# Kernel optimization log

Measured on AMD Instinct MI355X. Metric: run time of the kernel, lower is better.

## Reference

```python
"""One inference step (DEPTH layers) of a hybrid chunk-causal streaming encoder.

Per layer: h = RMSNorm(x); ONE combined input projection h @ w_in whose columns are split among
  * head group A (Conformer convolution module, 512 channels): GLU -> causal depthwise conv (width 31)
    -> LayerNorm over channels -> swish
  * head group B (differential attention, 4 heads, q/k head dim 64 per map, value dim 128):
    softmax(q1 k1^T + bias) - lambda * softmax(q2 k2^T + bias) over the block-causal chunk mask,
    T5 relative-position bias (32 buckets, table shared by all layers), per-head RMSNorm * (1 - lambda_init)
  outputs concatenated over groups -> ONE output projection -> residual add;
then h2 = RMSNorm(x); PEER product-key single-neuron expert retrieval (16384 experts, 8 heads, top-16)
-> residual add. A final RMSNorm closes the trunk.

Inputs:
  x_prompt   (BATCH, SEQ, D_MODEL)            first SEQ frames of BATCH new streams (positions 0..SEQ-1)
  x_sample   (DEC_BATCH, DEC_SEQ, D_MODEL)    next frames of DEC_BATCH running streams (positions PAST_LEN..)
  cache_k    (DEPTH, DEC_BATCH, PAST_LEN, N_HEADS, 2, HEAD_DIM)  cached k1/k2 rows
  cache_v    (DEPTH, DEC_BATCH, PAST_LEN, N_HEADS, V_DIM)        cached value rows
  state_conv (DEPTH, DEC_BATCH, CONV_WIDTH-1, C_CONV)            last GLU outputs feeding the depthwise conv
  + weights.
Returns the tuple
  (y_prompt  (BATCH, SEQ, D_MODEL),
   y_sample  (DEC_BATCH, DEC_SEQ, D_MODEL),
   k_prompt  (DEPTH, BATCH, SEQ, N_HEADS, 2, HEAD_DIM),
   v_prompt  (DEPTH, BATCH, SEQ, N_HEADS, V_DIM),
   conv_prompt (DEPTH, BATCH, CONV_WIDTH-1, C_CONV),
   k_sample  (DEPTH, DEC_BATCH, DEC_SEQ, N_HEADS, 2, HEAD_DIM),
   v_sample  (DEPTH, DEC_BATCH, DEC_SEQ, N_HEADS, V_DIM),
   conv_sample (DEPTH, DEC_BATCH, CONV_WIDTH-1, C_CONV)).
"""
import math
import jax, jax.numpy as jnp
from jax import lax

D_MODEL = 1024
BATCH = 16
SEQ = 2048
DEPTH = 1
DEC_BATCH = 8
DEC_SEQ = 64
PAST_LEN = 2048

CHUNK = 64
D_MIX = D_MODEL
C_CONV = D_MIX // 2
CONV_WIDTH = 31
N_HEADS = 4
HEAD_DIM = (D_MIX - C_CONV) // (2 * N_HEADS)
V_DIM = 2 * HEAD_DIM
QK_WIDTH = N_HEADS * 2 * HEAD_DIM
ATTN_WIDTH = N_HEADS * V_DIM
D_IN = 2 * C_CONV + 2 * QK_WIDTH + ATTN_WIDTH
N_BUCKETS = 32
MAX_DISTANCE = 128
Q_BLOCK = 128
N_KEYS = 128
N_EXPERTS = N_KEYS * N_KEYS
R_HEADS = 8
TOPK = 16
D_QUERY = 256
D_HALF = D_QUERY // 2
PEER_BLOCK = 128
EPS = 1e-6
NEG = -1e30


def _lambda_init(layer):
    return 0.8 - 0.6 * math.exp(-0.3 * layer)


def _rmsnorm(x, g):
    xf = x.astype(jnp.float32)
    y = xf * lax.rsqrt(jnp.mean(xf * xf, axis=-1, keepdims=True) + EPS)
    return (y * g.astype(jnp.float32)).astype(x.dtype)


def _rel_bucket(rel):
    nb = N_BUCKETS // 2
    max_exact = nb // 2
    ret = jnp.where(rel > 0, nb, 0)
    n = jnp.abs(rel)
    nf = jnp.maximum(n, 1).astype(jnp.float32)
    large = max_exact + (jnp.log(nf / max_exact) / math.log(MAX_DISTANCE / max_exact)
                         * (nb - max_exact)).astype(jnp.int32)
    large = jnp.minimum(large, nb - 1)
    return ret + jnp.where(n < max_exact, n, large)


def _project(x, g_mix, w_in):
    B, S, _ = x.shape
    z = _rmsnorm(x, g_mix) @ w_in
    glu_in, q, k, v = jnp.split(z, [2 * C_CONV, 2 * C_CONV + QK_WIDTH, 2 * C_CONV + 2 * QK_WIDTH], axis=-1)
    a = glu_in[..., :C_CONV] * jax.nn.sigmoid(glu_in[..., C_CONV:])
    q = q.reshape(B, S, N_HEADS, 2, HEAD_DIM)
    k = k.reshape(B, S, N_HEADS, 2, HEAD_DIM)
    v = v.reshape(B, S, N_HEADS, V_DIM)
    return a, q, k, v


def _conv_branch(a, left, conv_w, conv_b, ln_g, ln_b):
    padded = jnp.concatenate([left, a], axis=1)
    y = lax.conv_general_dilated(padded, conv_w[:, None, :], window_strides=(1,), padding='VALID',
                                 dimension_numbers=('NWC', 'WIO', 'NWC'), feature_group_count=C_CONV)
    yf = (y + conv_b).astype(jnp.float32)
    mu = jnp.mean(yf, axis=-1, keepdims=True)
    var = jnp.mean((yf - mu) ** 2, axis=-1, keepdims=True)
    yn = (yf - mu) * lax.rsqrt(var + EPS) * ln_g.astype(jnp.float32) + ln_b.astype(jnp.float32)
    return jax.nn.silu(yn).astype(a.dtype), padded[:, -(CONV_WIDTH - 1):]


def _diff_attn(q, k, v, q_pos, k_pos, rel_bias, lam):
    logits = jnp.einsum('bqhmd,bkhmd->bhmqk', q, k).astype(jnp.float32) * (HEAD_DIM ** -0.5)
    bias = jnp.moveaxis(rel_bias[_rel_bucket(k_pos[None, :] - q_pos[:, None])].astype(jnp.float32), -1, 0)
    logits = logits + bias[None, :, None]
    mask = (k_pos[None, :] // CHUNK) <= (q_pos[:, None] // CHUNK)
    p = jax.nn.softmax(jnp.where(mask, logits, NEG), axis=-1)
    attn = p[:, :, 0] - lam * p[:, :, 1]
    return jnp.einsum('bhqk,bkhe->bqhe', attn.astype(v.dtype), v)


def _subln(o, g, lambda_init):
    of = o.astype(jnp.float32)
    y = of * lax.rsqrt(jnp.mean(of * of, axis=-1, keepdims=True) + EPS) * g.astype(jnp.float32)
    y = y * (1.0 - lambda_init)
    B, S = o.shape[:2]
    return y.reshape(B, S, ATTN_WIDTH).astype(o.dtype)


def _peer(h, w_query, sub_keys, peer_u, peer_v):
    B, S, D = h.shape
    T = B * S
    n_blk = -(-T // PEER_BLOCK)
    flat = jnp.pad(h.reshape(T, D), ((0, n_blk * PEER_BLOCK - T), (0, 0))).reshape(n_blk, PEER_BLOCK, D)

    def one_block(xb):
        q = (xb @ w_query).reshape(PEER_BLOCK, R_HEADS, 2, D_HALF)
        s = jnp.einsum('trpd,rpnd->trpn', q, sub_keys).astype(jnp.float32)
        s_top, i_top = lax.top_k(s, TOPK)
        cand = s_top[:, :, 0, :, None] + s_top[:, :, 1, None, :]
        cand_idx = i_top[:, :, 0, :, None] * N_KEYS + i_top[:, :, 1, None, :]
        best, pos = lax.top_k(cand.reshape(PEER_BLOCK, R_HEADS, TOPK * TOPK), TOPK)
        idx = jnp.take_along_axis(cand_idx.reshape(PEER_BLOCK, R_HEADS, TOPK * TOPK), pos, axis=-1)
        gate = jax.nn.softmax(best, axis=-1)
        act = jax.nn.gelu(jnp.einsum('trkd,td->trk', peer_u[idx], xb).astype(jnp.float32), approximate=False)
        coef = (gate * act).astype(xb.dtype)
        return jnp.einsum('trk,trkd->td', coef, peer_v[idx])

    out = lax.map(one_block, flat)
    return out.reshape(n_blk * PEER_BLOCK, D)[:T].reshape(B, S, D)


def setup_inputs(seed: int = 0) -> dict:
    key = jax.random.key(seed)
    ks = jax.random.split(key, 24)
    nrm = lambda k, shape, s: jax.random.normal(k, shape, jnp.float32) * s
    return {
        "x_prompt": nrm(ks[0], (BATCH, SEQ, D_MODEL), 1.0),
        "x_sample": nrm(ks[1], (DEC_BATCH, DEC_SEQ, D_MODEL), 1.0),
        "cache_k": nrm(ks[2], (DEPTH, DEC_BATCH, PAST_LEN, N_HEADS, 2, HEAD_DIM), 1.0),
        "cache_v": nrm(ks[3], (DEPTH, DEC_BATCH, PAST_LEN, N_HEADS, V_DIM), 1.0),
        "state_conv": nrm(ks[4], (DEPTH, DEC_BATCH, CONV_WIDTH - 1, C_CONV), 0.5),
        "g_mix": 1.0 + nrm(ks[5], (DEPTH, D_MODEL), 0.02),
        "w_in": nrm(ks[6], (DEPTH, D_MODEL, D_IN), D_MODEL ** -0.5),
        "conv_w": nrm(ks[7], (DEPTH, CONV_WIDTH, C_CONV), CONV_WIDTH ** -0.5),
        "conv_b": nrm(ks[8], (DEPTH, C_CONV), 0.02),
        "conv_ln_g": 1.0 + nrm(ks[9], (DEPTH, C_CONV), 0.02),
        "conv_ln_b": nrm(ks[10], (DEPTH, C_CONV), 0.02),
        "lambda_q1": nrm(ks[11], (DEPTH, HEAD_DIM), 0.1),
        "lambda_k1": nrm(ks[12], (DEPTH, HEAD_DIM), 0.1),
        "lambda_q2": nrm(ks[13], (DEPTH, HEAD_DIM), 0.1),
        "lambda_k2": nrm(ks[14], (DEPTH, HEAD_DIM), 0.1),
        "subln_g": 1.0 + nrm(ks[15], (DEPTH, V_DIM), 0.02),
        "rel_bias": nrm(ks[16], (N_BUCKETS, N_HEADS), 0.5),
        "w_out": nrm(ks[17], (DEPTH, D_MIX, D_MODEL), D_MIX ** -0.5),
        "g_ffn": 1.0 + nrm(ks[18], (DEPTH, D_MODEL), 0.02),
        "w_query": nrm(ks[19], (DEPTH, D_MODEL, R_HEADS * D_QUERY), D_MODEL ** -0.5),
        "sub_keys": nrm(ks[20], (DEPTH, R_HEADS, 2, N_KEYS, D_HALF), D_HALF ** -0.5),
        "peer_u": nrm(ks[21], (DEPTH, N_EXPERTS, D_MODEL), D_MODEL ** -0.5),
        "peer_v": nrm(ks[22], (DEPTH, N_EXPERTS, D_MODEL), 0.25),
        "g_final": 1.0 + nrm(ks[23], (D_MODEL,), 0.02),
    }


def reference(x_prompt, x_sample, cache_k, cache_v, state_conv, g_mix, w_in, conv_w, conv_b,
              conv_ln_g, conv_ln_b, lambda_q1, lambda_k1, lambda_q2, lambda_k2, subln_g, rel_bias,
              w_out, g_ffn, w_query, sub_keys, peer_u, peer_v, g_final):
    B, S, _ = x_prompt.shape
    Bd, Sd, _ = x_sample.shape
    past = cache_k.shape[2]
    pos_p = jnp.arange(S, dtype=jnp.int32)
    pos_s = past + jnp.arange(Sd, dtype=jnp.int32)
    pos_all = jnp.arange(past + Sd, dtype=jnp.int32)

    xp, xs = x_prompt, x_sample
    kp_l, vp_l, cp_l, ks_l, vs_l, cs_l = [], [], [], [], [], []
    for l in range(DEPTH):
        lam_init = _lambda_init(l)
        lam = (jnp.exp(jnp.sum(lambda_q1[l].astype(jnp.float32) * lambda_k1[l].astype(jnp.float32)))
               - jnp.exp(jnp.sum(lambda_q2[l].astype(jnp.float32) * lambda_k2[l].astype(jnp.float32)))
               + lam_init)

        a_p, q_p, k_p, v_p = _project(xp, g_mix[l], w_in[l])
        zero_left = jnp.zeros((B, CONV_WIDTH - 1, C_CONV), a_p.dtype)
        conv_p, tail_p = _conv_branch(a_p, zero_left, conv_w[l], conv_b[l], conv_ln_g[l], conv_ln_b[l])
        outs = []
        for start in range(0, S, Q_BLOCK):
            stop = start + Q_BLOCK
            outs.append(_diff_attn(q_p[:, start:stop], k_p[:, :stop], v_p[:, :stop],
                                   pos_p[start:stop], pos_p[:stop], rel_bias, lam))
        att_p = _subln(jnp.concatenate(outs, axis=1), subln_g[l], lam_init)
        xp = xp + jnp.concatenate([conv_p, att_p], axis=-1) @ w_out[l]
        xp = xp + _peer(_rmsnorm(xp, g_ffn[l]), w_query[l], sub_keys[l], peer_u[l], peer_v[l])

        a_s, q_s, k_s, v_s = _project(xs, g_mix[l], w_in[l])
        conv_s, tail_s = _conv_branch(a_s, state_conv[l], conv_w[l], conv_b[l], conv_ln_g[l], conv_ln_b[l])
        keys = jnp.concatenate([cache_k[l], k_s], axis=1)
        vals = jnp.concatenate([cache_v[l], v_s], axis=1)
        att_s = _subln(_diff_attn(q_s, keys, vals, pos_s, pos_all, rel_bias, lam), subln_g[l], lam_init)
        xs = xs + jnp.concatenate([conv_s, att_s], axis=-1) @ w_out[l]
        xs = xs + _peer(_rmsnorm(xs, g_ffn[l]), w_query[l], sub_keys[l], peer_u[l], peer_v[l])

        kp_l.append(k_p); vp_l.append(v_p); cp_l.append(tail_p)
        ks_l.append(k_s); vs_l.append(v_s); cs_l.append(tail_s)

    y_prompt = _rmsnorm(xp, g_final)
    y_sample = _rmsnorm(xs, g_final)
    return (y_prompt, y_sample, jnp.stack(kp_l), jnp.stack(vp_l), jnp.stack(cp_l),
            jnp.stack(ks_l), jnp.stack(vs_l), jnp.stack(cs_l))
```

## Files before the change

### kernel.hip

```cpp
#include <hip/hip_runtime.h>
#include <hip/hip_cooperative_groups.h>
#include <cstdio>
#include <cstdint>
#include <cmath>
namespace cg = cooperative_groups;
#define CE_(a, b) do { const float t_ = fmaxf(a, b); b = fminf(a, b); a = t_; } while (0)
#define SORT16_DESC(V, O) do { CE_(V[(O)+0], V[(O)+1]); CE_(V[(O)+2], V[(O)+3]); CE_(V[(O)+0], V[(O)+2]); CE_(V[(O)+1], V[(O)+3]); CE_(V[(O)+1], V[(O)+2]); CE_(V[(O)+4], V[(O)+5]); CE_(V[(O)+6], V[(O)+7]); CE_(V[(O)+4], V[(O)+6]); CE_(V[(O)+5], V[(O)+7]); CE_(V[(O)+5], V[(O)+6]); CE_(V[(O)+0], V[(O)+4]); CE_(V[(O)+2], V[(O)+6]); CE_(V[(O)+2], V[(O)+4]); CE_(V[(O)+1], V[(O)+5]); CE_(V[(O)+3], V[(O)+7]); CE_(V[(O)+3], V[(O)+5]); CE_(V[(O)+1], V[(O)+2]); CE_(V[(O)+3], V[(O)+4]); CE_(V[(O)+5], V[(O)+6]); CE_(V[(O)+8], V[(O)+9]); CE_(V[(O)+10], V[(O)+11]); CE_(V[(O)+8], V[(O)+10]); CE_(V[(O)+9], V[(O)+11]); CE_(V[(O)+9], V[(O)+10]); CE_(V[(O)+12], V[(O)+13]); CE_(V[(O)+14], V[(O)+15]); CE_(V[(O)+12], V[(O)+14]); CE_(V[(O)+13], V[(O)+15]); CE_(V[(O)+13], V[(O)+14]); CE_(V[(O)+8], V[(O)+12]); CE_(V[(O)+10], V[(O)+14]); CE_(V[(O)+10], V[(O)+12]); CE_(V[(O)+9], V[(O)+13]); CE_(V[(O)+11], V[(O)+15]); CE_(V[(O)+11], V[(O)+13]); CE_(V[(O)+9], V[(O)+10]); CE_(V[(O)+11], V[(O)+12]); CE_(V[(O)+13], V[(O)+14]); CE_(V[(O)+0], V[(O)+8]); CE_(V[(O)+4], V[(O)+12]); CE_(V[(O)+4], V[(O)+8]); CE_(V[(O)+2], V[(O)+10]); CE_(V[(O)+6], V[(O)+14]); CE_(V[(O)+6], V[(O)+10]); CE_(V[(O)+2], V[(O)+4]); CE_(V[(O)+6], V[(O)+8]); CE_(V[(O)+10], V[(O)+12]); CE_(V[(O)+1], V[(O)+9]); CE_(V[(O)+5], V[(O)+13]); CE_(V[(O)+5], V[(O)+9]); CE_(V[(O)+3], V[(O)+11]); CE_(V[(O)+7], V[(O)+15]); CE_(V[(O)+7], V[(O)+11]); CE_(V[(O)+3], V[(O)+5]); CE_(V[(O)+7], V[(O)+9]); CE_(V[(O)+11], V[(O)+13]); CE_(V[(O)+1], V[(O)+2]); CE_(V[(O)+3], V[(O)+4]); CE_(V[(O)+5], V[(O)+6]); CE_(V[(O)+7], V[(O)+8]); CE_(V[(O)+9], V[(O)+10]); CE_(V[(O)+11], V[(O)+12]); CE_(V[(O)+13], V[(O)+14]); } while (0)
#define BITONIC16_DESC(V, O) do { CE_(V[(O)+0], V[(O)+8]); CE_(V[(O)+1], V[(O)+9]); CE_(V[(O)+2], V[(O)+10]); CE_(V[(O)+3], V[(O)+11]); CE_(V[(O)+4], V[(O)+12]); CE_(V[(O)+5], V[(O)+13]); CE_(V[(O)+6], V[(O)+14]); CE_(V[(O)+7], V[(O)+15]); CE_(V[(O)+0], V[(O)+4]); CE_(V[(O)+1], V[(O)+5]); CE_(V[(O)+2], V[(O)+6]); CE_(V[(O)+3], V[(O)+7]); CE_(V[(O)+8], V[(O)+12]); CE_(V[(O)+9], V[(O)+13]); CE_(V[(O)+10], V[(O)+14]); CE_(V[(O)+11], V[(O)+15]); CE_(V[(O)+0], V[(O)+2]); CE_(V[(O)+1], V[(O)+3]); CE_(V[(O)+4], V[(O)+6]); CE_(V[(O)+5], V[(O)+7]); CE_(V[(O)+8], V[(O)+10]); CE_(V[(O)+9], V[(O)+11]); CE_(V[(O)+12], V[(O)+14]); CE_(V[(O)+13], V[(O)+15]); CE_(V[(O)+0], V[(O)+1]); CE_(V[(O)+2], V[(O)+3]); CE_(V[(O)+4], V[(O)+5]); CE_(V[(O)+6], V[(O)+7]); CE_(V[(O)+8], V[(O)+9]); CE_(V[(O)+10], V[(O)+11]); CE_(V[(O)+12], V[(O)+13]); CE_(V[(O)+14], V[(O)+15]); } while (0)
namespace pg8 {
#define PG8_LAS __attribute__((address_space(3)))
typedef unsigned short bf16_t;
typedef short bf16x8 __attribute__((ext_vector_type(8)));
typedef float f32x4 __attribute__((ext_vector_type(4)));
typedef unsigned u32x4 __attribute__((ext_vector_type(4)));
constexpr int BM = 256, BK = 64, HALF = 128, HTB = HALF * BK * 2  , STAGE_BYTES = 8 * HTB, NXCD = 8, WGM = 8;

__host__ __device__ __forceinline__ int lds_byte(int r, int c) { const int st = (r >> 4) * 2 + (c >> 5), rr = r & 15, cc = c & 31, ob = rr * 64 + cc * 2; return st * 1024 + (ob ^ (((ob >> 9) & 1) << 5)); }
__host__ __device__ __forceinline__ void stage_rc(int b, int& R, int& C) { const int st = b / 1024, sb = b % 1024, swz = sb ^ (((sb >> 9) & 1) << 5); R = (st >> 1) * 16 + swz / 64; C = (st & 1) * 32 + (swz % 64) / 2; }
__host__ __device__ __forceinline__ int perm32(int rho) { const int n = rho >> 4, i = rho & 15; return 8 * (i >> 2) + 4 * n + (i & 3); }

struct Unit { int pm, pn; };
struct Gemm { const bf16_t* A; const bf16_t* Bt; int M, N, K; };

struct StaticOrder {
// ... 183 lines not shown
constexpr int SKV = 2112;
constexpr float EPS = 1e-6f;
constexpr float LOG2E = 1.4426950408889634f;
constexpr float QSCALE = 0.125f * LOG2E;

constexpr long OUT_Y = 0;
constexpr long OUT_KP = 34078720L, OUT_VP = 50855936L, OUT_CONVP = 67633152L, OUT_KS = 67878912L, OUT_VS = 68141056L, OUT_CONVS = 68403200L, OUT_TOTAL = 68526080L;

constexpr size_t MiB = 1u << 20;
constexpr size_t WS_CTL = 0, CTL_BYTES = 1 * MiB;
constexpr size_t WS_WINT = 1 * MiB;
constexpr size_t WS_WOUTT = 6 * MiB;
constexpr size_t WS_WQT = 8 * MiB;
constexpr size_t WS_SK = 12 * MiB;
constexpr size_t WS_PU8 = 16 * MiB;
constexpr size_t WS_PV8 = 32 * MiB;
constexpr size_t WS_SCU = 48 * MiB;
constexpr size_t WS_SCV = 49 * MiB;
constexpr size_t WS_KS = 80 * MiB;
constexpr size_t WS_VS = 97 * MiB;
constexpr size_t WS_H = 114 * MiB;
constexpr size_t WS_A = 179 * MiB;
constexpr size_t WS_Q = 212 * MiB;
constexpr size_t WS_QP = 114 * MiB;
constexpr size_t WS_KP = 245 * MiB;
constexpr size_t WS_VP = 277 * MiB;
constexpr size_t WS_MIX = 309 * MiB;
constexpr size_t WS_H2 = 309 * MiB;
constexpr size_t WS_TK = 375 * MiB;
constexpr size_t WS_IDX = 408 * MiB;
constexpr size_t WS_GATE = 425 * MiB;
constexpr size_t WS_PACT = 114 * MiB;
constexpr size_t WS_COEF = 375 * MiB;
constexpr size_t WS_END = 442 * MiB;
static_assert(WS_H + (size_t)NT * 1024 * 2 <= WS_A && WS_A + (size_t)NT * 512 * 2 <= WS_Q && WS_Q + (size_t)NT * 512 * 2 <= WS_KP, "R1");
static_assert(WS_QP + (size_t)NT * 2048 * 2 <= WS_KP && WS_KP + (size_t)NP * 512 * 2 <= WS_VP && WS_VP + (size_t)NP * 512 * 2 <= WS_MIX, "ws map");
static_assert(WS_MIX + (size_t)NT * 1024 * 2 <= WS_TK && WS_TK + (size_t)NT * 256 * 4 <= WS_IDX && WS_IDX + (size_t)NT * 128 * 4 <= WS_GATE && WS_GATE + (size_t)NT * 128 * 4 <= WS_END, "ws map 2");
static_assert(WS_KS + (size_t)8 * SKV * 512 * 2 <= WS_VS && WS_VS + (size_t)8 * SKV * 512 * 2 <= WS_H, "ws map 3");

constexpr int RING_BYTES = 131072;
constexpr int BIAS_OFF = RING_BYTES;
constexpr int MISC_OFF = RING_BYTES + 5120;
constexpr int LDS_BYTES = MISC_OFF + 1024;

struct Params {
    const float* in[24];
    float* out;
    unsigned char* ws;
};

__device__ __forceinline__ unsigned cvtpk(float lo, float hi) { return pg8::cvt_pk_bf16(lo, hi); }
__device__ __forceinline__ float bflo(unsigned w) { return __uint_as_float(w << 16); }
__device__ __forceinline__ float bfhi(unsigned w) { return __uint_as_float(w & 0xffff0000u); }
__device__ __forceinline__ float wave_sum(float v) {
#pragma unroll
    for (int o = 1; o < 64; o <<= 1) v += __shfl_xor(v, o);
    return v;
}
typedef float f32x2 __attribute__((ext_vector_type(2)));
#define DPP_ADD(v, ctrl) v += __builtin_bit_cast(float, __builtin_amdgcn_update_dpp(0, __builtin_bit_cast(int, v), ctrl, 0xf, 0xf, true))
__device__ __forceinline__ float rl_f(float v, int l) { return __uint_as_float(__builtin_amdgcn_readlane(__float_as_uint(v), l)); }
__device__ __forceinline__ float wave_total(float v) {
    DPP_ADD(v, 0xB1); DPP_ADD(v, 0x4E); DPP_ADD(v, 0x141); DPP_ADD(v, 0x140);
    return (rl_f(v, 0) + rl_f(v, 16)) + (rl_f(v, 32) + rl_f(v, 48));
}
typedef __bf16 bf16x2_t __attribute__((ext_vector_type(2)));
__device__ __forceinline__ float dot2(unsigned a, unsigned b, float acc) {
// ... 95 lines not shown
#pragma unroll
                        for (int j = 0; j < 4; ++j) a[j] = x[j] / (1.f + __expf(-g[j]));
                        *(u32x2*)(A + (size_t)row * 512 + c) = pack4(a);
                        if (toff >= 0) *(f32x4*)(out + toff + c) = a;
                    }
                }
        } else {
            const int sec = (pn - 4) >> 1, colbase = ((pn - 4) & 1) * 256;
#pragma unroll
            for (int ai = 0; ai < 2; ++ai)
#pragma unroll
                for (int m = 0; m < 4; ++m) {
                    const int row = row0 + ai * HALF + m * 16;
                    const bool isp = row < NP; const int rr = row - NP;
                    bf16_t* bdst; float* fdst;
                    if (sec == 0) { bdst = Q + (size_t)row * 512; fdst = nullptr; }
                    else if (sec == 1) { bdst = isp ? KP + (size_t)row * 512 : KS + ((size_t)(rr >> 6) * SKV + 2048 + (rr & 63)) * 512; fdst = isp ? out + OUT_KP + (size_t)row * 512 : out + OUT_KS + (size_t)rr * 512; }
                    else { bdst = isp ? VP + (size_t)row * 512 : VS + ((size_t)(rr >> 6) * SKV + 2048 + (rr & 63)) * 512; fdst = isp ? out + OUT_VP + (size_t)row * 512 : out + OUT_VS + (size_t)rr * 512; }
#pragma unroll
                    for (int bj = 0; bj < 2; ++bj)
#pragma unroll
                        for (int n = 0; n < 2; ++n) {
                            const int col = colbase + 128 * bj + 32 * wc + 16 * n + 4 * fq;
                            const f32x4 v = acc[ai][bj][m][n];
                            if (sec == 0) { *(u32x2*)(bdst + col) = pack4(v * QSCALE); }
                            else { *(u32x2*)(bdst + col) = pack4(v); *(f32x4*)(fdst + col) = v; }
                        }
                }
        }
    }
};
struct EpiRes {
    static constexpr bool PERM = false, AFTER_DRAIN = false;
    const float* xp; const float* xs; float* out;
    __device__ __forceinline__ void operator()(const f32x4 (&acc)[2][2][4][2], const Unit& u, int wr, int wc, int fr, int fq) const {
        const int row0 = u.pm * BM + wr * 64 + fr;
#pragma unroll
        for (int ai = 0; ai < 2; ++ai)
#pragma unroll
            for (int m = 0; m < 4; ++m) {
                const int row = row0 + ai * HALF + m * 16;
                const float* xr = row < NP ? xp + (size_t)row * DM : xs + (size_t)(row - NP) * DM;
                float* orow = out + (size_t)row * DM;
#pragma unroll
                for (int bj = 0; bj < 2; ++bj)
#pragma unroll
                    for (int n = 0; n < 2; ++n) {
                        const int col = u.pn * BM + 128 * bj + 32 * wc + 16 * n + 4 * fq;
                        *(f32x4*)(orow + col) = *(const f32x4*)(xr + col) + acc[ai][bj][m][n];
                    }
            }
    }
};
}

__device__ __forceinline__ int winrow(int n) { return n < 1024 ? (256 * ((n & 511) >> 7) + 128 * (n >> 9) + (n & 127)) : n; }
template <bool WIN> __device__ __forceinline__ void transpose_item(const float* W, int K, int N, bf16_t* WT, LAS float* scr, int item, int lane) {
    const int nblk = N / 32, kb = item / nblk, nb = item % nblk, k0 = 64 * kb, n0 = 32 * nb;
#pragma unroll 8
    for (int i = 0; i < 32; ++i) { const int kk = 2 * i + (lane >> 5); scr[kk * 33 + (lane & 31)] = W[(size_t)(k0 + kk) * N + n0 + (lane & 31)]; }
    LDS_WAIT();
    const int c = lane & 7;
#pragma unroll
    for (int j = 0; j < 4; ++j) {
        const int n = (lane >> 3) + 8 * j; const LAS float* s = scr + (8 * c) * 33 + n;
        u32x4 o; o.x = cvtpk(s[0 * 33], s[1 * 33]); o.y = cvtpk(s[2 * 33], s[3 * 33]); o.z = cvtpk(s[4 * 33], s[5 * 33]); o.w = cvtpk(s[6 * 33], s[7 * 33]);
        const int dr = WIN ? winrow(n0 + n) : (n0 + n);
        *(u32x4*)(WT + (size_t)dr * K + k0 + 8 * c) = o;
    }
    LDS_WAIT();
}
__device__ __forceinline__ void cvt_stream(const float* src, bf16_t* dst, size_t n8, size_t gt, size_t ngt) {
    for (size_t i = gt; i < n8; i += ngt) {
        const f32x4 a = *(const f32x4*)(src + i * 8), b = *(const f32x4*)(src + i * 8 + 4);
        u32x4 o; o.x = cvtpk(a[0], a[1]); o.y = cvtpk(a[2], a[3]); o.z = cvtpk(b[0], b[1]); o.w = cvtpk(b[2], b[3]);
        *(u32x4*)(dst + i * 8) = o;
    }
}
__device__ __forceinline__ void cvt_cache(const float* src, bf16_t* dst, size_t gt, size_t ngt) {
    const size_t n8 = (size_t)8 * 2048 * 512 / 8;
    for (size_t i = gt; i < n8; i += ngt) {
        const size_t e = i * 8; const size_t row = e >> 9, col = e & 511; const size_t drow = (row >> 11) * SKV + (row & 2047);
        const f32x4 a = *(const f32x4*)(src + e), b = *(const f32x4*)(src + e + 4);
// ... 326 lines not shown
        if (mode == 1 && u >= N_SAMPLE_UNITS + N_PROMPT_UNITS) continue;
        if (mode == 2 && u < N_SAMPLE_UNITS + N_PROMPT_UNITS) continue;
        int tid_ = tid; asm volatile("" : "+v"(tid_));
        if (u < N_SAMPLE_UNITS + N_PROMPT_UNITS) {
            const int v = u - N_SAMPLE_UNITS; const int bh = v & 63; const bool smp = u < N_SAMPLE_UNITS;
            attn_unit(p, lds, smp ? 1 : 0, smp ? (u >> 2) : (bh >> 2), smp ? (u & 3) : (bh & 3), smp ? 0 : 15 - (v >> 6), lam, tid_, tid_ & 63, wid);
        } else conv_unit(p, lds, u - N_SAMPLE_UNITS - N_PROMPT_UNITS, tid_, tid_ & 63, wid);
    }
}
}

template <class F> __device__ __forceinline__ void mini_gemm(const bf16_t* A, const bf16_t* Bt, int N, int lane, int wave, F epi) {
    const int ntasks = 16 * (N / 64), G = gridDim.x;
    const int fr = lane & 15, fq = lane >> 4;
    for (int task = wave * G + (int)blockIdx.x; task < ntasks; task += 8 * G) {
        const int rb = task & 15, cb = task >> 4;
        pg8::f32x4 acc[2][4];
#pragma unroll
        for (int m = 0; m < 2; ++m)
#pragma unroll
            for (int n = 0; n < 4; ++n) acc[m][n] = (pg8::f32x4){0.f, 0.f, 0.f, 0.f};
        const bf16_t* ap = A + (size_t)(rb * 32 + fr) * 1024 + 8 * fq;
        const bf16_t* bp = Bt + (size_t)(cb * 64 + fr) * 1024 + 8 * fq;
#pragma unroll 4
        for (int k0 = 0; k0 < 1024; k0 += 32) {
            const bf16x8 a0 = *(const bf16x8*)(ap + k0), a1 = *(const bf16x8*)(ap + 16 * 1024 + k0);
            bf16x8 b[4];
#pragma unroll
            for (int n = 0; n < 4; ++n) b[n] = *(const bf16x8*)(bp + (size_t)n * 16 * 1024 + k0);
#pragma unroll
            for (int n = 0; n < 4; ++n) { acc[0][n] = __builtin_amdgcn_mfma_f32_16x16x32_bf16(b[n], a0, acc[0][n], 0, 0, 0); acc[1][n] = __builtin_amdgcn_mfma_f32_16x16x32_bf16(b[n], a1, acc[1][n], 0, 0, 0); }
        }
#pragma unroll
        for (int m = 0; m < 2; ++m)
#pragma unroll
            for (int n = 0; n < 4; ++n) epi(rb * 32 + 16 * m + fr, cb * 64 + 16 * n + 4 * fq, acc[m][n]);
    }
}

__device__ __forceinline__ void phase3b(const Params& p, int lane, int wave) {
    const int gw = blockIdx.x * 8 + wave, NGW = gridDim.x * 8;
    bf16_t* H2 = (bf16_t*)(p.ws + WS_H2);
    for (int m = gw; m < NT; m += 2 * NGW) { const int m2 = m + NGW < NT ? m + NGW : m; rms_row2_bf16(p.out + (size_t)m * DM, p.out + (size_t)m2 * DM, p.in[18], H2 + (size_t)m * DM, H2 + (size_t)m2 * DM, lane); }
}

constexpr int P4B_KPITCH = 272, P4B_K_BYTES = 128 * P4B_KPITCH, P4B_Q_BYTES = 32 * P4B_KPITCH;
static_assert(P4B_K_BYTES + 8 * P4B_Q_BYTES <= RING_BYTES, "P4b LDS map");
__device__ __forceinline__ void phase4b(const Params& p, LAS unsigned char* lds, int tid, int lane, int wave) {
    const bf16_t* QP = (const bf16_t*)(p.ws + WS_QP); const bf16_t* SK = (const bf16_t*)(p.ws + WS_SK);
    float* TK = (float*)(p.ws + WS_TK);
    const int r32 = lane & 31, hi = lane >> 5;
    const int G = gridDim.x;
    for (int rp = blockIdx.x & 15; rp < 16; rp += (G < 16 ? G : 16)) {
        const int nbr = (G - rp + 15) >> 4, member = (int)blockIdx.x >> 4;
        __syncthreads();
        for (int c = tid; c < 128 * 16; c += 512) { const int row = c >> 4, ch = c & 15; *(LAS u32x4*)(lds + row * P4B_KPITCH + ch * 16) = *(const u32x4*)(SK + ((size_t)rp * 128 + row) * 128 + ch * 8); }
        __syncthreads();
        LAS unsigned char* qs = lds + P4B_K_BYTES + wave * P4B_Q_BYTES;
        for (int tg = member * 8 + wave; tg < NT / 32; tg += nbr * 8) {
            const int t0 = tg * 32;
#pragma unroll
            for (int i = 0; i < 8; ++i) { const int row = 4 * i + (lane >> 4), ch = lane & 15; *(LAS u32x4*)(qs + row * P4B_KPITCH + ch * 16) = *(const u32x4*)(QP + (size_t)(t0 + row) * 2048 + rp * 128 + ch * 8); }
            bf16x8 qf[8];
#pragma unroll
            for (int s = 0; s < 8; ++s) qf[s] = *(const LAS bf16x8*)(qs + r32 * P4B_KPITCH + (2 * s + hi) * 16);
            float v[64];
#pragma unroll
            for (int mt = 0; mt < 4; ++mt) {
                f32x16 S;
// ... 29 lines not shown
    const float* TK = (const float*)(p.ws + WS_TK);
    int* IDX = (int*)(p.ws + WS_IDX); float* GATE = (float*)(p.ws + WS_GATE);
    const float NEG_INF = -__builtin_huge_valf();
    for (int item = blockIdx.x * 512 + tid; item < NT * 8; item += gridDim.x * 512) {
        const int tok = item >> 3, r = item & 7;
        const f32x4* pa = (const f32x4*)(TK + ((size_t)tok * 16 + 2 * r) * 16);
        float a[16], b[16]; int ia[16], ib[16];
#pragma unroll
        for (int q = 0; q < 4; ++q) { const f32x4 x = pa[q], y = pa[4 + q];
#pragma unroll
            for (int j = 0; j < 4; ++j) { a[4 * q + j] = x[j]; b[4 * q + j] = y[j]; } }
#pragma unroll
        for (int i = 0; i < 16; ++i) { const unsigned ua = __float_as_uint(a[i]), ub = __float_as_uint(b[i]); ia[i] = 127 - (int)(ua & 127u); ib[i] = 127 - (int)(ub & 127u); a[i] = __uint_as_float(ua & ~127u); b[i] = __uint_as_float(ub & ~127u); }
        float cv[50]; int cid[50];
        {
            int c = 0;
#pragma unroll
            for (int i = 0; i < 16; ++i)
#pragma unroll
                for (int j = 0; j < 16; ++j)
                    if ((i + 1) * (j + 1) <= 16) { const float s = a[i] + b[j]; cv[c] = __uint_as_float((__float_as_uint(s) & ~63u) | (unsigned)(63 - c)); cid[c] = ia[i] * 128 + ib[j]; ++c; }
        }
        float best[16]; int bid[16];
#pragma unroll
        for (int it = 0; it < 16; ++it) {
            float mx = cv[0];
#pragma unroll
            for (int c = 1; c < 50; ++c) mx = fmaxf(mx, cv[c]);
            int id = 0;
#pragma unroll
            for (int c = 0; c < 50; ++c) { const bool hit = cv[c] == mx; id = hit ? cid[c] : id; cv[c] = hit ? NEG_INF : cv[c]; }
            best[it] = __uint_as_float(__float_as_uint(mx) & ~63u); bid[it] = id;
        }
        float e[16], sum = 0.f;
#pragma unroll
        for (int k = 0; k < 16; ++k) { e[k] = __expf(best[k] - best[0]); sum += e[k]; }
        const float rinv = 1.f / sum;
        int* io = IDX + (size_t)tok * 128 + r * 16; float* go = GATE + (size_t)tok * 128 + r * 16;
#pragma unroll
        for (int k = 0; k < 16; ++k) { io[k] = bid[k]; go[k] = e[k] * rinv; }
    }
}

__device__ __forceinline__ float gelu_erf(float x) { return 0.5f * x * (1.f + erff(x * 0.70710678118654752f)); }
__device__ __forceinline__ void fp8x16_to_f32(const u32x4 q, float (&f)[16]) {
    const f32x2 c0 = __builtin_amdgcn_cvt_pk_f32_fp8(q.x, false), c1 = __builtin_amdgcn_cvt_pk_f32_fp8(q.x, true), c2 = __builtin_amdgcn_cvt_pk_f32_fp8(q.y, false), c3 = __builtin_amdgcn_cvt_pk_f32_fp8(q.y, true);
    const f32x2 c4 = __builtin_amdgcn_cvt_pk_f32_fp8(q.z, false), c5 = __builtin_amdgcn_cvt_pk_f32_fp8(q.z, true), c6 = __builtin_amdgcn_cvt_pk_f32_fp8(q.w, false), c7 = __builtin_amdgcn_cvt_pk_f32_fp8(q.w, true);
    f[0] = c0.x; f[1] = c0.y; f[2] = c1.x; f[3] = c1.y; f[4] = c2.x; f[5] = c2.y; f[6] = c3.x; f[7] = c3.y;
    f[8] = c4.x; f[9] = c4.y; f[10] = c5.x; f[11] = c5.y; f[12] = c6.x; f[13] = c6.y; f[14] = c7.x; f[15] = c7.y;
}
__device__ __forceinline__ void slice_group(int& x, int& gwx, int& nwx, int wave) {
    x = blockIdx.x & 7; const int nbx = ((int)gridDim.x - x + 7) >> 3; gwx = ((int)blockIdx.x >> 3) * 8 + wave; nwx = nbx * 8;
}
__device__ __forceinline__ void phase5u(const Params& p, LAS unsigned char* lds, int lane, int wave) {
    int x, gwx, nwx; slice_group(x, gwx, nwx, wave);
    const unsigned char* PU8 = p.ws + WS_PU8 + (size_t)x * 16384 * 128;
    const bf16_t* H2 = (const bf16_t*)(p.ws + WS_H2) + 128 * x;
    const int* IDX = (const int*)(p.ws + WS_IDX); float* PACT = (float*)(p.ws + WS_PACT) + (size_t)x * NT * 128;
    LAS int* l_idx = (LAS int*)(lds + wave * 512);
    const int g = lane >> 3, sub = lane & 7;
    const unsigned char* rowp = PU8 + sub * 16;
    int r_idxA = 0, r_idxB = 0;
    u32x4 hA0, hA1, hB0, hB1; hA0 = hA1 = hB0 = hB1 = (u32x4){0u, 0u, 0u, 0u};
    u32x4 qA[16], qB[16];
#define P5U_LOADIDX(T) do { if ((T) < NT) { r_idxA = IDX[(size_t)(T) * 128 + lane]; r_idxB = IDX[(size_t)(T) * 128 + 64 + lane]; } } while (0)
#define P5U_ISSUE(Q, H0, H1, T) do { if ((T) < NT) { l_idx[lane] = r_idxA; l_idx[64 + lane] = r_idxB; \
        H0 = *(const u32x4*)(H2 + (size_t)(T) * DM + 16 * sub); H1 = *(const u32x4*)(H2 + (size_t)(T) * DM + 16 * sub + 8); \
        _Pragma("unroll") for (int q_ = 0; q_ < 4; ++q_) { const u32x4 iv = *(const LAS u32x4*)(l_idx + 16 * g + 4 * q_); \
            Q[4 * q_] = *(const u32x4*)(rowp + (size_t)iv.x * 128); Q[4 * q_ + 1] = *(const u32x4*)(rowp + (size_t)iv.y * 128); \
            Q[4 * q_ + 2] = *(const u32x4*)(rowp + (size_t)iv.z * 128); Q[4 * q_ + 3] = *(const u32x4*)(rowp + (size_t)iv.w * 128); } } } while (0)
#define P5U_COMPUTE(Q, H0, H1, T) do { \
        f32x2 hf[8]; \
        hf[0] = (f32x2){bflo(H0.x), bfhi(H0.x)}; hf[1] = (f32x2){bflo(H0.y), bfhi(H0.y)}; hf[2] = (f32x2){bflo(H0.z), bfhi(H0.z)}; hf[3] = (f32x2){bflo(H0.w), bfhi(H0.w)}; \
        hf[4] = (f32x2){bflo(H1.x), bfhi(H1.x)}; hf[5] = (f32x2){bflo(H1.y), bfhi(H1.y)}; hf[6] = (f32x2){bflo(H1.z), bfhi(H1.z)}; hf[7] = (f32x2){bflo(H1.w), bfhi(H1.w)}; \
        float resA = 0.f, resB = 0.f; \
        _Pragma("unroll") for (int i = 0; i < 16; ++i) { \
            f32x2 s2 = __builtin_amdgcn_cvt_pk_f32_fp8(Q[i].x, false) * hf[0]; \
            s2 = __builtin_elementwise_fma(__builtin_amdgcn_cvt_pk_f32_fp8(Q[i].x, true), hf[1], s2); \
            s2 = __builtin_elementwise_fma(__builtin_amdgcn_cvt_pk_f32_fp8(Q[i].y, false), hf[2], s2); \
            s2 = __builtin_elementwise_fma(__builtin_amdgcn_cvt_pk_f32_fp8(Q[i].y, true), hf[3], s2); \
            s2 = __builtin_elementwise_fma(__builtin_amdgcn_cvt_pk_f32_fp8(Q[i].z, false), hf[4], s2); \
            s2 = __builtin_elementwise_fma(__builtin_amdgcn_cvt_pk_f32_fp8(Q[i].z, true), hf[5], s2); \
            s2 = __builtin_elementwise_fma(__builtin_amdgcn_cvt_pk_f32_fp8(Q[i].w, false), hf[6], s2); \
            s2 = __builtin_elementwise_fma(__builtin_amdgcn_cvt_pk_f32_fp8(Q[i].w, true), hf[7], s2); \
            float sr = s2.x + s2.y; \
            DPP_ADD(sr, 0xB1); DPP_ADD(sr, 0x4E); DPP_ADD(sr, 0x141); \
            if (i < 8) resA = (sub == i) ? sr : resA; else resB = (sub == i - 8) ? sr : resB; } \
        PACT[(size_t)(T) * 128 + 16 * g + sub] = resA; PACT[(size_t)(T) * 128 + 16 * g + 8 + sub] = resB; } while (0)
    int tok = gwx;
    P5U_LOADIDX(tok);
    P5U_ISSUE(qA, hA0, hA1, tok);
    P5U_LOADIDX(tok + nwx);
    for (; tok < NT; tok += 2 * nwx) {
        P5U_ISSUE(qB, hB0, hB1, tok + nwx);
        P5U_LOADIDX(tok + 2 * nwx);
        P5U_COMPUTE(qA, hA0, hA1, tok);
        if (tok + nwx >= NT) break;
        P5U_ISSUE(qA, hA0, hA1, tok + 2 * nwx);
        P5U_LOADIDX(tok + 3 * nwx);
        P5U_COMPUTE(qB, hB0, hB1, tok + nwx);
    }
#undef P5U_LOADIDX
#undef P5U_ISSUE
#undef P5U_COMPUTE
}
__device__ __forceinline__ void phase5c(const Params& p, int tid) {
    const float* PACT = (const float*)(p.ws + WS_PACT); const float* SCU = (const float*)(p.ws + WS_SCU); const float* SCV = (const float*)(p.ws + WS_SCV);
    const int* IDX = (const int*)(p.ws + WS_IDX); const float* GATE = (const float*)(p.ws + WS_GATE); float* COEF = (float*)(p.ws + WS_COEF);
    const size_t n = (size_t)NT * 128, n4 = n / 4, stride = (size_t)gridDim.x * 512;
    for (size_t i0 = (size_t)blockIdx.x * 512 + tid; i0 < n4; i0 += 2 * stride) {
        f32x4 a[2], g[2]; u32x4 e[2]; f32x4 pa[2][8];
#pragma unroll
        for (int u = 0; u < 2; ++u) {
            const size_t it = (i0 + u * stride < n4 ? i0 + u * stride : i0) * 4;
#pragma unroll
            for (int xx = 0; xx < 8; ++xx) pa[u][xx] = *(const f32x4*)(PACT + (size_t)xx * n + it);
            e[u] = *(const u32x4*)(IDX + it); g[u] = *(const f32x4*)(GATE + it);
        }
        float su[2][4], sv[2][4];
#pragma unroll
        for (int u = 0; u < 2; ++u)
#pragma unroll
            for (int j = 0; j < 4; ++j) { su[u][j] = SCU[e[u][j]]; sv[u][j] = SCV[e[u][j]]; }
#pragma unroll
        for (int u = 0; u < 2; ++u) {
            a[u] = ((pa[u][0] + pa[u][1]) + (pa[u][2] + pa[u][3])) + ((pa[u][4] + pa[u][5]) + (pa[u][6] + pa[u][7]));
            f32x4 c;
#pragma unroll
            for (int j = 0; j < 4; ++j) c[j] = g[u][j] * gelu_erf(a[u][j] * su[u][j]) * sv[u][j];
            if (i0 + u * stride < n4) *(f32x4*)(COEF + (i0 + u * stride) * 4) = c;
        }
    }
}

constexpr int P5V_LDS_PER_WAVE = 1024 + 8 * 136 * 4;
__device__ __forceinline__ void phase5v(const Params& p, LAS unsigned char* lds, int lane, int wave) {
    int x, gwx, nwx; slice_group(x, gwx, nwx, wave);
    const unsigned char* PV8 = p.ws + WS_PV8 + (size_t)x * 16384 * 128;
    const int* IDX = (const int*)(p.ws + WS_IDX); const float* COEF = (const float*)(p.ws + WS_COEF);
    LAS int* l_idx = (LAS int*)(lds + wave * P5V_LDS_PER_WAVE); LAS float* l_cf = (LAS float*)(l_idx + 128); LAS float* red = l_cf + 128;
    const int g = lane >> 3, sub = lane & 7;
    const unsigned char* rowp = PV8 + sub * 16;
    const int c1 = 16 * (lane & 7) + (lane >> 3);
    int r_idxA = 0, r_idxB = 0; float r_cA = 0.f, r_cB = 0.f;
    u32x4 qA[16], qB[16]; f32x4 cfA[4], cfB[4]; float xA0 = 0.f, xA1 = 0.f, xB0 = 0.f, xB1 = 0.f;
#define P5V_LOADIDX(T) do { if ((T) < NT) { r_idxA = IDX[(size_t)(T) * 128 + lane]; r_idxB = IDX[(size_t)(T) * 128 + 64 + lane]; r_cA = COEF[(size_t)(T) * 128 + lane]; r_cB = COEF[(size_t)(T) * 128 + 64 + lane]; } } while (0)
#define P5V_ISSUE(Q, CF, X0, X1, T) do { if ((T) < NT) { l_idx[lane] = r_idxA; l_idx[64 + lane] = r_idxB; l_cf[lane] = r_cA; l_cf[64 + lane] = r_cB; \
        { const float* xr_ = p.out + (size_t)(T) * DM + 128 * x; X0 = xr_[c1]; X1 = xr_[c1 + 8]; } \
        _Pragma("unroll") for (int q_ = 0; q_ < 4; ++q_) { const u32x4 iv = *(const LAS u32x4*)(l_idx + 16 * g + 4 * q_); CF[q_] = *(const LAS f32x4*)(l_cf + 16 * g + 4 * q_); \
            Q[4 * q_] = *(const u32x4*)(rowp + (size_t)iv.x * 128); Q[4 * q_ + 1] = *(const u32x4*)(rowp + (size_t)iv.y * 128); \
            Q[4 * q_ + 2] = *(const u32x4*)(rowp + (size_t)iv.z * 128); Q[4 * q_ + 3] = *(const u32x4*)(rowp + (size_t)iv.w * 128); } } } while (0)
#define P5V_COMPUTE(Q, CF, X0, X1, T) do { \
        f32x2 acc[8]; \
        _Pragma("unroll") for (int j = 0; j < 8; ++j) acc[j] = (f32x2){0.f, 0.f}; \
        _Pragma("unroll") for (int i = 0; i < 16; ++i) { \
            const float cs_ = CF[i >> 2][i & 3]; const f32x2 c2 = (f32x2){cs_, cs_}; \
            acc[0] = __builtin_elementwise_fma(__builtin_amdgcn_cvt_pk_f32_fp8(Q[i].x, false), c2, acc[0]); \
            acc[1] = __builtin_elementwise_fma(__builtin_amdgcn_cvt_pk_f32_fp8(Q[i].x, true), c2, acc[1]); \
            acc[2] = __builtin_elementwise_fma(__builtin_amdgcn_cvt_pk_f32_fp8(Q[i].y, false), c2, acc[2]); \
            acc[3] = __builtin_elementwise_fma(__builtin_amdgcn_cvt_pk_f32_fp8(Q[i].y, true), c2, acc[3]); \
            acc[4] = __builtin_elementwise_fma(__builtin_amdgcn_cvt_pk_f32_fp8(Q[i].z, false), c2, acc[4]); \
            acc[5] = __builtin_elementwise_fma(__builtin_amdgcn_cvt_pk_f32_fp8(Q[i].z, true), c2, acc[5]); \
// ... 51 lines not shown
    XcdBarrier bar = xcd_barrier_post((unsigned*)(p.ws + WS_CTL) + 4096, MISC + 8);
#define GSYNC() xcd_barrier(bar)

#ifndef RPT_MASK
#define RPT_MASK 0
#endif
#if RPT_MASK
#define RPT(bit) for (int rpt_ = 0; rpt_ < (((RPT_MASK) >> (bit)) & 1) + 1; ++rpt_)
#else
#define RPT(bit) if (constexpr int rpt_ = 0; true)
#endif
    RPT(0) { PHASE_IDS(); phase0(p, lds, tid, lane, wave); grid.sync(); }
    RPT(1) {
        PHASE_IDS();
        pg8::Gemm g{(const bf16_t*)(p.ws + WS_H), (const bf16_t*)(p.ws + WS_WINT), NT, DIN, 1024};
        pg8::StaticOrder S; S.init(NT, DIN, G, (int)blockIdx.x);
        pg8::EpiProj E{(bf16_t*)(p.ws + WS_A), (bf16_t*)(p.ws + WS_Q), (bf16_t*)(p.ws + WS_KP), (bf16_t*)(p.ws + WS_VP), (bf16_t*)(p.ws + WS_KS), (bf16_t*)(p.ws + WS_VS), p.out};
        pg8::gemm_phase<pg8::EpiProj, pg8::StaticOrder, true, true>(lds, g, S, E);
        {
            const int nwg = (NT / 256) * (DIN / 256), rem = nwg % G, c = (int)blockIdx.x;
            if (rem == 0) prep_late(p, lds, tid, lane, wave, c, G);
            else if (c >= rem) prep_late(p, lds, tid, lane, wave, c - rem, G - rem);
        }
        GSYNC();
    }
    #ifndef P2MODE
#define P2MODE 0
#endif
    RPT(2) { PHASE_IDS(); att::phase2(p, lds, tid, lane, wave, rpt_, (((RPT_MASK) >> 2) & 1) && rpt_ == 0 ? P2MODE : 0); GSYNC(); }
    RPT(3) {
        PHASE_IDS();
        pg8::Gemm g{(const bf16_t*)(p.ws + WS_MIX), (const bf16_t*)(p.ws + WS_WOUTT), NP, 1024, 1024};
        pg8::StaticOrder S; S.init(NP, 1024, G, (int)blockIdx.x);
        pg8::EpiRes E{p.in[0], p.in[1], p.out};
        pg8::gemm_phase<pg8::EpiRes, pg8::StaticOrder, true, true>(lds, g, S, E);
        {
            const float* xs = p.in[1]; float* xo = p.out + (size_t)NP * DM;
            mini_gemm((const bf16_t*)(p.ws + WS_MIX) + (size_t)NP * DM, (const bf16_t*)(p.ws + WS_WOUTT), 1024, lane, wave,
                      [=](int row, int col, pg8::f32x4 v) { *(pg8::f32x4*)(xo + (size_t)row * DM + col) = *(const pg8::f32x4*)(xs + (size_t)row * DM + col) + v; });
        }
        GSYNC();
    }
    RPT(4) { PHASE_IDS(); phase3b(p, lane, wave); GSYNC(); }
    RPT(5) {
        PHASE_IDS();
        pg8::Gemm g{(const bf16_t*)(p.ws + WS_H2), (const bf16_t*)(p.ws + WS_WQT), NP, 2048, 1024};
        pg8::StaticOrder S; S.init(NP, 2048, G, (int)blockIdx.x);
        pg8::EpiBf16<0> E{(bf16_t*)(p.ws + WS_QP), 2048, nullptr, 0, 0, 1.f};
        pg8::gemm_phase<pg8::EpiBf16<0>, pg8::StaticOrder, true, true>(lds, g, S, E);
        {
            bf16_t* qo = (bf16_t*)(p.ws + WS_QP) + (size_t)NP * 2048;
            mini_gemm((const bf16_t*)(p.ws + WS_H2) + (size_t)NP * DM, (const bf16_t*)(p.ws + WS_WQT), 2048, lane, wave,
                      [=](int row, int col, pg8::f32x4 v) { *(u32x2*)(qo + (size_t)row * 2048 + col) = pg8::pack4(v); });
        }
        GSYNC();
    }
    RPT(6) { PHASE_IDS(); phase4b(p, lds, tid, lane, wave); GSYNC(); }
    RPT(7) { PHASE_IDS(); phase5a(p, tid); GSYNC(); }
    RPT(8) { PHASE_IDS(); phase5u(p, lds, lane, wave); GSYNC(); }
    RPT(9) { PHASE_IDS(); phase5c(p, tid); GSYNC(); }
    { PHASE_IDS(); phase5v(p, lds, lane, wave); }
    GSYNC();
    { PHASE_IDS(); phase6(p, lane, wave); }
}

extern "C" void kernel_launch(void* const* d_in, const int* in_sizes, int n_in, void* d_out, int out_size, void* d_ws, size_t ws_size, hipStream_t stream) {
    static int grid = 0;
    if (grid == 0) {
        if (n_in != 24 || out_size != (int)OUT_TOTAL || ws_size < WS_END) { fprintf(stderr, "kernel_launch: unexpected shapes: n_in %d out %d ws %zu (need %zu)\n", n_in, out_size, ws_size, (size_t)WS_END); grid = -1; return; }
        int dev = 0, cus = 0, per_cu = 0;
        (void)hipGetDevice(&dev);
        (void)hipDeviceGetAttribute(&cus, hipDeviceAttributeMultiprocessorCount, dev);
        if (hipFuncSetAttribute((const void*)fwd_megakernel, hipFuncAttributeMaxDynamicSharedMemorySize, LDS_BYTES) != hipSuccess) { fprintf(stderr, "kernel_launch: hipFuncSetAttribute failed\n"); grid = -1; return; }
        if (hipOccupancyMaxActiveBlocksPerMultiprocessor(&per_cu, (const void*)fwd_megakernel, 512, LDS_BYTES) != hipSuccess || per_cu < 1) { fprintf(stderr, "kernel_launch: occupancy query gave %d\n", per_cu); per_cu = 1; }
        (void)hipGetLastError();
        grid = cus * 1;
        if (per_cu < 1) grid = -1;
    }
    if (grid < 0) return;
    (void)hipMemsetAsync((char*)d_ws + WS_CTL, 0, CTL_BYTES, stream);
    Params p{};
    for (int i = 0; i < 24; ++i) p.in[i] = (const float*)d_in[i];
    p.out = (float*)d_out; p.ws = (unsigned char*)d_ws;
    void* args[] = {&p};
    hipError_t e = hipLaunchCooperativeKernel((const void*)fwd_megakernel, dim3(grid), dim3(512), args, LDS_BYTES, stream);
    if (e != hipSuccess) fprintf(stderr, "cooperative launch failed: %s (grid %d)\n", hipGetErrorString(e), grid);
// ... 2 lines not shown
```

Before: 1.772 ms.

## Fold FFN RMSNorm into output-projection epilogue and defer rstd scaling

Measured after the change: 1.750 ms. Within noise of the previous version (-1.2%).

```diff
diff --git a/kernel.hip b/kernel.hip
--- a/kernel.hip
+++ b/kernel.hip
@@ -239,7 +239,10 @@
 constexpr size_t WS_GATE = 425 * MiB;
 constexpr size_t WS_PACT = 114 * MiB;
 constexpr size_t WS_COEF = 375 * MiB;
-constexpr size_t WS_END = 442 * MiB;
+constexpr size_t WS_XG = 442 * MiB;
+constexpr size_t WS_SSQ = 507 * MiB;
+constexpr size_t WS_RSTD = 510 * MiB;
+constexpr size_t WS_END = 511 * MiB;
 static_assert(WS_H + (size_t)NT * 1024 * 2 <= WS_A && WS_A + (size_t)NT * 512 * 2 <= WS_Q && WS_Q + (size_t)NT * 512 * 2 <= WS_KP, "R1");
 static_assert(WS_QP + (size_t)NT * 2048 * 2 <= WS_KP && WS_KP + (size_t)NP * 512 * 2 <= WS_VP && WS_VP + (size_t)NP * 512 * 2 <= WS_MIX, "ws map");
 static_assert(WS_MIX + (size_t)NT * 1024 * 2 <= WS_TK && WS_TK + (size_t)NT * 256 * 4 <= WS_IDX && WS_IDX + (size_t)NT * 128 * 4 <= WS_GATE && WS_GATE + (size_t)NT * 128 * 4 <= WS_END, "ws map 2");
@@ -401,23 +404,34 @@
 };
 struct EpiRes {
     static constexpr bool PERM = false, AFTER_DRAIN = false;
-    const float* xp; const float* xs; float* out;
+    const float* xp; const float* xs; float* out; bf16_t* xg; const float* gff; float* ssq;
     __device__ __forceinline__ void operator()(const f32x4 (&acc)[2][2][4][2], const Unit& u, int wr, int wc, int fr, int fq) const {
         const int row0 = u.pm * BM + wr * 64 + fr;
+        f32x4 gg[2][2];
+#pragma unroll
+        for (int bj = 0; bj < 2; ++bj)
+#pragma unroll
+            for (int n = 0; n < 2; ++n) gg[bj][n] = *(const f32x4*)(gff + u.pn * BM + 128 * bj + 32 * wc + 16 * n + 4 * fq);
 #pragma unroll
         for (int ai = 0; ai < 2; ++ai)
 #pragma unroll
             for (int m = 0; m < 4; ++m) {
                 const int row = row0 + ai * HALF + m * 16;
                 const float* xr = row < NP ? xp + (size_t)row * DM : xs + (size_t)(row - NP) * DM;
-                float* orow = out + (size_t)row * DM;
+                float* orow = out + (size_t)row * DM; bf16_t* grow = xg + (size_t)row * DM;
+                float sq = 0.f;
 #pragma unroll
                 for (int bj = 0; bj < 2; ++bj)
 #pragma unroll
                     for (int n = 0; n < 2; ++n) {
                         const int col = u.pn * BM + 128 * bj + 32 * wc + 16 * n + 4 * fq;
-                        *(f32x4*)(orow + col) = *(const f32x4*)(xr + col) + acc[ai][bj][m][n];
+                        const f32x4 v = *(const f32x4*)(xr + col) + acc[ai][bj][m][n];
+                        *(f32x4*)(orow + col) = v;
+                        *(u32x2*)(grow + col) = pack4(v * gg[bj][n]);
+                        sq += (v[0] * v[0] + v[1] * v[1]) + (v[2] * v[2] + v[3] * v[3]);
                     }
+                sq += __shfl_xor(sq, 16); sq += __shfl_xor(sq, 32);
+                if (fq == 0) ssq[(size_t)row * 16 + u.pn * 4 + wc] = sq;
             }
     }
 };
@@ -810,9 +824,7 @@
             for (int n = 0; n < 4; ++n) { acc[0][n] = __builtin_amdgcn_mfma_f32_16x16x32_bf16(b[n], a0, acc[0][n], 0, 0, 0); acc[1][n] = __builtin_amdgcn_mfma_f32_16x16x32_bf16(b[n], a1, acc[1][n], 0, 0, 0); }
         }
 #pragma unroll
-        for (int m = 0; m < 2; ++m)
-#pragma unroll
-            for (int n = 0; n < 4; ++n) epi(rb * 32 + 16 * m + fr, cb * 64 + 16 * n + 4 * fq, acc[m][n]);
+        for (int m = 0; m < 2; ++m) epi(rb * 32 + 16 * m + fr, cb, fq, acc[m]);
     }
 }
 
@@ -908,9 +920,15 @@
             for (int c = 0; c < 50; ++c) { const bool hit = cv[c] == mx; id = hit ? cid[c] : id; cv[c] = hit ? NEG_INF : cv[c]; }
             best[it] = __uint_as_float(__float_as_uint(mx) & ~63u); bid[it] = id;
         }
+        float ssum = 0.f;
+        { const f32x4* sp = (const f32x4*)((const float*)(p.ws + WS_SSQ) + (size_t)tok * 16);
+#pragma unroll
+          for (int q = 0; q < 4; ++q) { const f32x4 v4 = sp[q]; ssum += (v4[0] + v4[1]) + (v4[2] + v4[3]); } }
+        const float rstd = 1.f / sqrtf(ssum * (1.f / DM) + EPS);
+        if (r == 0) ((float*)(p.ws + WS_RSTD))[tok] = rstd;
         float e[16], sum = 0.f;
 #pragma unroll
-        for (int k = 0; k < 16; ++k) { e[k] = __expf(best[k] - best[0]); sum += e[k]; }
+        for (int k = 0; k < 16; ++k) { e[k] = __expf((best[k] - best[0]) * rstd); sum += e[k]; }
         const float rinv = 1.f / sum;
         int* io = IDX + (size_t)tok * 128 + r * 16; float* go = GATE + (size_t)tok * 128 + r * 16;
 #pragma unroll
@@ -931,7 +949,7 @@
 __device__ __forceinline__ void phase5u(const Params& p, LAS unsigned char* lds, int lane, int wave) {
     int x, gwx, nwx; slice_group(x, gwx, nwx, wave);
     const unsigned char* PU8 = p.ws + WS_PU8 + (size_t)x * 16384 * 128;
-    const bf16_t* H2 = (const bf16_t*)(p.ws + WS_H2) + 128 * x;
+    const bf16_t* H2 = (const bf16_t*)(p.ws + WS_XG) + 128 * x;
     const int* IDX = (const int*)(p.ws + WS_IDX); float* PACT = (float*)(p.ws + WS_PACT) + (size_t)x * NT * 128;
     LAS int* l_idx = (LAS int*)(lds + wave * 512);
     const int g = lane >> 3, sub = lane & 7;
@@ -982,16 +1000,16 @@
 }
 __device__ __forceinline__ void phase5c(const Params& p, int tid) {
     const float* PACT = (const float*)(p.ws + WS_PACT); const float* SCU = (const float*)(p.ws + WS_SCU); const float* SCV = (const float*)(p.ws + WS_SCV);
-    const int* IDX = (const int*)(p.ws + WS_IDX); const float* GATE = (const float*)(p.ws + WS_GATE); float* COEF = (float*)(p.ws + WS_COEF);
+    const int* IDX = (const int*)(p.ws + WS_IDX); const float* GATE = (const float*)(p.ws + WS_GATE); float* COEF = (float*)(p.ws + WS_COEF); const float* RSTD = (const float*)(p.ws + WS_RSTD);
     const size_t n = (size_t)NT * 128, n4 = n / 4, stride = (size_t)gridDim.x * 512;
     for (size_t i0 = (size_t)blockIdx.x * 512 + tid; i0 < n4; i0 += 2 * stride) {
-        f32x4 a[2], g[2]; u32x4 e[2]; f32x4 pa[2][8];
+        f32x4 a[2], g[2]; u32x4 e[2]; f32x4 pa[2][8]; float rs[2];
 #pragma unroll
         for (int u = 0; u < 2; ++u) {
             const size_t it = (i0 + u * stride < n4 ? i0 + u * stride : i0) * 4;
 #pragma unroll
             for (int xx = 0; xx < 8; ++xx) pa[u][xx] = *(const f32x4*)(PACT + (size_t)xx * n + it);
-            e[u] = *(const u32x4*)(IDX + it); g[u] = *(const f32x4*)(GATE + it);
+            e[u] = *(const u32x4*)(IDX + it); g[u] = *(const f32x4*)(GATE + it); rs[u] = RSTD[it >> 7];
         }
         float su[2][4], sv[2][4];
 #pragma unroll
@@ -1003,7 +1021,7 @@
             a[u] = ((pa[u][0] + pa[u][1]) + (pa[u][2] + pa[u][3])) + ((pa[u][4] + pa[u][5]) + (pa[u][6] + pa[u][7]));
             f32x4 c;
 #pragma unroll
-            for (int j = 0; j < 4; ++j) c[j] = g[u][j] * gelu_erf(a[u][j] * su[u][j]) * sv[u][j];
+            for (int j = 0; j < 4; ++j) c[j] = g[u][j] * gelu_erf(a[u][j] * (rs[u] * su[u][j])) * sv[u][j];
             if (i0 + u * stride < n4) *(f32x4*)(COEF + (i0 + u * stride) * 4) = c;
         }
     }
@@ -1121,26 +1139,40 @@
         PHASE_IDS();
         pg8::Gemm g{(const bf16_t*)(p.ws + WS_MIX), (const bf16_t*)(p.ws + WS_WOUTT), NP, 1024, 1024};
         pg8::StaticOrder S; S.init(NP, 1024, G, (int)blockIdx.x);
-        pg8::EpiRes E{p.in[0], p.in[1], p.out};
+        pg8::EpiRes E{p.in[0], p.in[1], p.out, (bf16_t*)(p.ws + WS_XG), p.in[18], (float*)(p.ws + WS_SSQ)};
         pg8::gemm_phase<pg8::EpiRes, pg8::StaticOrder, true, true>(lds, g, S, E);
         {
-            const float* xs = p.in[1]; float* xo = p.out + (size_t)NP * DM;
+            const float* xs = p.in[1]; float* xo = p.out + (size_t)NP * DM; bf16_t* go = (bf16_t*)(p.ws + WS_XG) + (size_t)NP * DM; const float* gff = p.in[18]; float* sso = (float*)(p.ws + WS_SSQ) + (size_t)NP * 16;
             mini_gemm((const bf16_t*)(p.ws + WS_MIX) + (size_t)NP * DM, (const bf16_t*)(p.ws + WS_WOUTT), 1024, lane, wave,
-                      [=](int row, int col, pg8::f32x4 v) { *(pg8::f32x4*)(xo + (size_t)row * DM + col) = *(const pg8::f32x4*)(xs + (size_t)row * DM + col) + v; });
+                      [=](int row, int cb, int fq, const pg8::f32x4 (&a)[4]) {
+                          float sq = 0.f;
+#pragma unroll
+                          for (int n = 0; n < 4; ++n) {
+                              const int col = cb * 64 + 16 * n + 4 * fq;
+                              const pg8::f32x4 v = *(const pg8::f32x4*)(xs + (size_t)row * DM + col) + a[n];
+                              *(pg8::f32x4*)(xo + (size_t)row * DM + col) = v;
+                              *(u32x2*)(go + (size_t)row * DM + col) = pg8::pack4(v * *(const pg8::f32x4*)(gff + col));
+                              sq += (v[0] * v[0] + v[1] * v[1]) + (v[2] * v[2] + v[3] * v[3]);
+                          }
+                          sq += __shfl_xor(sq, 16); sq += __shfl_xor(sq, 32);
+                          if (fq == 0) sso[(size_t)row * 16 + cb] = sq;
+                      });
         }
         GSYNC();
     }
-    RPT(4) { PHASE_IDS(); phase3b(p, lane, wave); GSYNC(); }
     RPT(5) {
         PHASE_IDS();
-        pg8::Gemm g{(const bf16_t*)(p.ws + WS_H2), (const bf16_t*)(p.ws + WS_WQT), NP, 2048, 1024};
+        pg8::Gemm g{(const bf16_t*)(p.ws + WS_XG), (const bf16_t*)(p.ws + WS_WQT), NP, 2048, 1024};
         pg8::StaticOrder S; S.init(NP, 2048, G, (int)blockIdx.x);
         pg8::EpiBf16<0> E{(bf16_t*)(p.ws + WS_QP), 2048, nullptr, 0, 0, 1.f};
         pg8::gemm_phase<pg8::EpiBf16<0>, pg8::StaticOrder, true, true>(lds, g, S, E);
         {
             bf16_t* qo = (bf16_t*)(p.ws + WS_QP) + (size_t)NP * 2048;
-            mini_gemm((const bf16_t*)(p.ws + WS_H2) + (size_t)NP * DM, (const bf16_t*)(p.ws + WS_WQT), 2048, lane, wave,
-                      [=](int row, int col, pg8::f32x4 v) { *(u32x2*)(qo + (size_t)row * 2048 + col) = pg8::pack4(v); });
+            mini_gemm((const bf16_t*)(p.ws + WS_XG) + (size_t)NP * DM, (const bf16_t*)(p.ws + WS_WQT), 2048, lane, wave,
+                      [=](int row, int cb, int fq, const pg8::f32x4 (&a)[4]) {
+#pragma unroll
+                          for (int n = 0; n < 4; ++n) *(u32x2*)(qo + (size_t)row * 2048 + cb * 64 + 16 * n + 4 * fq) = pg8::pack4(a[n]);
+                      });
         }
         GSYNC();
     }
```
